# Kernel optimization log

Measured on AMD Instinct MI355X. Metric: run time of the kernel, lower is better.

## Reference

```python
import jax
import jax.numpy as jnp
from jax import lax

D_MODEL = 1024
BATCH = 2
SEQ = 8192
DEPTH = 2

GRID_W = 64
CTX_LEN = 256
EPS = 1e-6

LSTM_HEADS = 4
LSTM_DIM = 128
LSTM_WIDTH = LSTM_HEADS * LSTM_DIM
LSTM_CONV = 5
LSTM_CHUNK = 128

ATTN_HEADS = 8
ATTN_KV_HEADS = 2
ATTN_GROUP = ATTN_HEADS // ATTN_KV_HEADS
ATTN_DIM = 64
ATTN_WINDOW = 128
ATTN_BLOCK = 128
ROPE_BASE = 10000.0

AB_SPLITS = (LSTM_WIDTH, LSTM_WIDTH, LSTM_WIDTH, LSTM_WIDTH, 4 * LSTM_HEADS,
             ATTN_HEADS * ATTN_DIM, ATTN_KV_HEADS * ATTN_DIM, ATTN_KV_HEADS * ATTN_DIM)
AB_IN = sum(AB_SPLITS)
AB_OFFSETS = tuple(sum(AB_SPLITS[:i + 1]) for i in range(len(AB_SPLITS) - 1))
AB_MIX = LSTM_WIDTH + ATTN_HEADS * ATTN_DIM

GM_CHUNK = 128
GM_GROUPS = 8
GM_HALF = 2 * D_MODEL

N_EXPERTS = 16
EC_FACTOR = 2
D_EXPERT = D_MODEL


def rmsnorm(x, g):
    xf = x.astype(jnp.float32)
    y = xf * lax.rsqrt(jnp.mean(xf * xf, axis=-1, keepdims=True) + EPS)
    return (y * g.astype(jnp.float32)).astype(x.dtype)


def layernorm(x, g, b):
    xf = x.astype(jnp.float32)
    mu = jnp.mean(xf, axis=-1, keepdims=True)
    var = jnp.mean(jnp.square(xf - mu), axis=-1, keepdims=True)
    return ((xf - mu) * lax.rsqrt(var + EPS) * g.astype(jnp.float32) + b.astype(jnp.float32)).astype(x.dtype)


def adaln(cond, w, b):
    m = jax.nn.silu(cond) @ w + b
    return jnp.split(m[..., None, :], 6, axis=-1)


def modulate(x, g, shift, scale):
    return rmsnorm(x, g) * (1 + scale) + shift


def axial_rope(n, dim):
    rows = n // GRID_W
    row = jnp.repeat(jnp.arange(rows), GRID_W).astype(jnp.float32)
    col = jnp.tile(jnp.arange(GRID_W), rows).astype(jnp.float32)
    nf = dim // 4
    inv = ROPE_BASE ** (-jnp.arange(nf, dtype=jnp.float32) / nf)
    ang = jnp.concatenate([row[:, None] * inv, col[:, None] * inv], axis=-1)
    return jnp.cos(ang), jnp.sin(ang)


def apply_rope(x, cos, sin):
    x1, x2 = jnp.split(x.astype(jnp.float32), 2, axis=-1)
    c = cos[None, :, None, :]
    s = sin[None, :, None, :]
    return jnp.concatenate([x1 * c - x2 * s, x2 * c + x1 * s], axis=-1).astype(x.dtype)


def centred_depthwise_conv(x, w):
    return lax.conv_general_dilated(
        x, w[:, None, :].astype(x.dtype), window_strides=(1,),
        padding=[(LSTM_CONV // 2, LSTM_CONV // 2)],
        dimension_numbers=('NWC', 'WIO', 'NWC'), feature_group_count=x.shape[-1])


def zero_state(batch):
    return (jnp.zeros((batch, LSTM_HEADS, LSTM_DIM, LSTM_DIM), jnp.float32),
            jnp.zeros((batch, LSTM_HEADS, LSTM_DIM), jnp.float32),
            jnp.zeros((batch, LSTM_HEADS), jnp.float32))


def mlstm_state_update(state, k, v, logi, logf):
    cm, nv, m = state
    b = jnp.cumsum(logf, axis=-1)
    g = b[..., -1]
    w = g[..., None] - b + logi
    m_new = jnp.maximum(g + m, jnp.max(w, axis=-1))
    decay = jnp.exp(g + m - m_new)
    wt = jnp.exp(w - m_new[..., None])
    c_new = decay[..., None, None] * cm + jnp.einsum('bhl,bhlv,bhlk->bhvk', wt, v, k)
    n_new = decay[..., None] * nv + jnp.einsum('bhl,bhlk->bhk', wt, k)
    return (c_new, n_new, m_new)


def mlstm_chunk(state, q, k, v, logi, logf):
    cm, nv, m = state
    length = q.shape[-2]
    b = jnp.cumsum(logf, axis=-1)
    order = jnp.tril(jnp.ones((length, length), bool))
    log_d = jnp.where(order, b[..., :, None] - b[..., None, :] + logi[..., None, :], -jnp.inf)
    log_inter = b + m[..., None]
    m_row = jnp.maximum(log_inter, jnp.max(log_d, axis=-1))
    s = jnp.einsum('bhqd,bhkd->bhqk', q, k) * jnp.exp(log_d - m_row[..., None])
    a = jnp.exp(log_inter - m_row)
    num = jnp.einsum('bhqk,bhkv->bhqv', s, v) + a[..., None] * jnp.einsum('bhvk,bhqk->bhqv', cm, q)
    den = jnp.sum(s, axis=-1) + a * jnp.einsum('bhk,bhqk->bhq', nv, q)
    h = num / jnp.maximum(jnp.abs(den), jnp.exp(-m_row))[..., None]
    return mlstm_state_update(state, k, v, logi, logf), h


def mlstm_scan(q, k, v, logi, logf, state0):
    bsz, heads, n, d = q.shape
    nc = n // LSTM_CHUNK

    def to_chunks(t):
        t = t.reshape(t.shape[:2] + (nc, LSTM_CHUNK) + t.shape[3:])
        return jnp.moveaxis(t, 2, 0)

    state, h = lax.scan(lambda st, xs: mlstm_chunk(st, *xs), state0,
                        tuple(to_chunks(t) for t in (q, k, v, logi, logf)))
    return jnp.moveaxis(h, 0, 2).reshape(bsz, heads, n, d), state


def mlstm_inputs(aq, ak, av, ag, conv_w, gate_b):
    bsz, n, _ = aq.shape
    qk = jax.nn.silu(centred_depthwise_conv(jnp.concatenate([aq, ak], axis=-1), conv_w))
    q, k = jnp.split(qk, 2, axis=-1)
    heads = lambda t: t.reshape(bsz, n, LSTM_HEADS, LSTM_DIM).transpose(0, 2, 1, 3).astype(jnp.float32)
    gates = (ag + gate_b).astype(jnp.float32).reshape(bsz, n, 4, LSTM_HEADS).transpose(2, 0, 3, 1)
    fwd = (gates[0], jax.nn.log_sigmoid(gates[1]))
    bwd = (gates[2], jax.nn.log_sigmoid(gates[3]))
    return heads(q), heads(k) * LSTM_DIM ** -0.5, heads(av), fwd, bwd


def mlstm_output(h, o, g):
    bsz, heads, n, d = h.shape
    h = h.transpose(0, 2, 1, 3)
    h = h * lax.rsqrt(jnp.mean(h * h, axis=-1, keepdims=True) + EPS)
    h = h.reshape(bsz, n, heads * d) * g.astype(jnp.float32)
    return (h * jax.nn.sigmoid(o.astype(jnp.float32))).astype(o.dtype)


def window_attn(q, k, v, kc, vc, sink):
    bsz, n = q.shape[0], q.shape[1]
    nb = n // ATTN_BLOCK
    nctx = kc.shape[1]
    qb = q.reshape(bsz, nb, ATTN_BLOCK, ATTN_KV_HEADS, ATTN_GROUP, ATTN_DIM)

    def windows(t):
        tp = jnp.pad(t, ((0, 0), (ATTN_BLOCK, ATTN_BLOCK), (0, 0), (0, 0)))
        tp = tp.reshape(bsz, nb + 2, ATTN_BLOCK, ATTN_KV_HEADS, ATTN_DIM)
        return jnp.concatenate([tp[:, :-2], tp[:, 1:-1], tp[:, 2:]], axis=2)

    kw, vw = windows(k), windows(v)
    qpos = jnp.arange(nb)[:, None] * ATTN_BLOCK + jnp.arange(ATTN_BLOCK)[None]
    kpos = jnp.arange(nb)[:, None] * ATTN_BLOCK - ATTN_BLOCK + jnp.arange(3 * ATTN_BLOCK)[None]
    valid = ((jnp.abs(qpos[:, :, None] - kpos[:, None, :]) <= ATTN_WINDOW)
             & (kpos[:, None, :] >= 0) & (kpos[:, None, :] < n))
    scale = ATTN_DIM ** -0.5
    s_loc = jnp.einsum('bnqgrd,bnkgd->bngrqk', qb, kw).astype(jnp.float32) * scale
    s_loc = jnp.where(valid[None, :, None, None], s_loc, -jnp.inf)
    s_ctx = jnp.einsum('bnqgrd,bcgd->bngrqc', qb, kc).astype(jnp.float32) * scale
    s_sink = jnp.broadcast_to(sink.reshape(ATTN_KV_HEADS, ATTN_GROUP).astype(jnp.float32)[None, None, :, :, None, None],
                              s_loc.shape[:-1] + (1,))
    p = jax.nn.softmax(jnp.concatenate([s_loc, s_ctx, s_sink], axis=-1), axis=-1).astype(v.dtype)
    w3 = 3 * ATTN_BLOCK
    out = (jnp.einsum('bngrqk,bnkgd->bnqgrd', p[..., :w3], vw)
           + jnp.einsum('bngrqc,bcgd->bnqgrd', p[..., w3:w3 + nctx], vc))
    return out.reshape(bsz, n, ATTN_HEADS * ATTN_DIM)


def context_attn(q, k, v, sink):
    bsz, nctx = q.shape[0], q.shape[1]
    qg = q.reshape(bsz, nctx, ATTN_KV_HEADS, ATTN_GROUP, ATTN_DIM)
    s = jnp.einsum('bqgrd,bkgd->bgrqk', qg, k).astype(jnp.float32) * ATTN_DIM ** -0.5
    s_sink = jnp.broadcast_to(sink.reshape(ATTN_KV_HEADS, ATTN_GROUP).astype(jnp.float32)[None, :, :, None, None],
                              s.shape[:-1] + (1,))
    p = jax.nn.softmax(jnp.concatenate([s, s_sink], axis=-1), axis=-1).astype(v.dtype)
    out = jnp.einsum('bgrqk,bkgd->bqgrd', p[..., :nctx], v)
    return out.reshape(bsz, nctx, ATTN_HEADS * ATTN_DIM)


def mixer_ab(hx, hc, ctx_needed, w_in, conv_w, gate_b, head_g, sink, w_out, cos, sin):
    bsz, n, _ = hx.shape
    nctx = hc.shape[1]
    aqx, akx, avx, aox, agx, bqx, bkx, bvx = jnp.split(hx @ w_in, AB_OFFSETS, axis=-1)
    aqc, akc, avc, aoc, agc, bqc, bkc, bvc = jnp.split(hc @ w_in, AB_OFFSETS, axis=-1)
    rev = lambda t: jnp.flip(t, axis=2)

    qx, kx, vx, fx, bx = mlstm_inputs(aqx, akx, avx, agx, conv_w, gate_b)
    qc, kc, vc, fc, bc = mlstm_inputs(aqc, akc, avc, agc, conv_w, gate_b)
    zero = zero_state(bsz)
    if ctx_needed:
        hcf, st_f = mlstm_scan(qc, kc, vc, fc[0], fc[1], zero)
        hcb, st_b = mlstm_scan(rev(qc), rev(kc), rev(vc), rev(bc[0]), rev(bc[1]), zero)
    else:
        st_f = mlstm_state_update(zero, kc, vc, fc[0], fc[1])
        st_b = mlstm_state_update(zero, rev(kc), rev(vc), rev(bc[0]), rev(bc[1]))
    hxf, _ = mlstm_scan(qx, kx, vx, fx[0], fx[1], st_f)
    hxb, _ = mlstm_scan(rev(qx), rev(kx), rev(vx), rev(bx[0]), rev(bx[1]), st_b)
    a_x = mlstm_output(hxf + rev(hxb), aox, head_g)

    q_lat = apply_rope(bqx.reshape(bsz, n, ATTN_HEADS, ATTN_DIM), cos, sin)
    k_lat = apply_rope(bkx.reshape(bsz, n, ATTN_KV_HEADS, ATTN_DIM), cos, sin)
    v_lat = bvx.reshape(bsz, n, ATTN_KV_HEADS, ATTN_DIM)
    k_ctx = bkc.reshape(bsz, nctx, ATTN_KV_HEADS, ATTN_DIM)
    v_ctx = bvc.reshape(bsz, nctx, ATTN_KV_HEADS, ATTN_DIM)
    b_x = window_attn(q_lat, k_lat, v_lat, k_ctx, v_ctx, sink)

    y_x = jnp.concatenate([a_x, b_x], axis=-1) @ w_out
    y_c = None
    if ctx_needed:
        a_c = mlstm_output(hcf + rev(hcb), aoc, head_g)
        b_c = context_attn(bqc.reshape(bsz, nctx, ATTN_HEADS, ATTN_DIM), k_ctx, v_ctx, sink)
        y_c = jnp.concatenate([a_c, b_c], axis=-1) @ w_out
    return y_x, y_c


def mixer_chunk_gmlp(h, w_in, ln_g, ln_b, w_s, b_s, w_out):
    bsz, n, _ = h.shape
    u, v = jnp.split(jax.nn.gelu(h @ w_in), 2, axis=-1)
    v = layernorm(v, ln_g, ln_b).reshape(bsz, n // GM_CHUNK, GM_CHUNK, GM_GROUPS, GM_HALF // GM_GROUPS)
    v = jnp.einsum('gpq,bnqgc->bnpgc', w_s, v) + b_s.T[None, None, :, :, None]
    return (u * v.reshape(bsz, n, GM_HALF)) @ w_out


def ec_moe(h, w_router, w_gate, w_up, w_down):
    n, d = h.shape[1], h.shape[2]
    cap = max(1, EC_FACTOR * n // N_EXPERTS)
    aff = jax.nn.softmax((h @ w_router).astype(jnp.float32), axis=-1)
    gate, idx = lax.top_k(jnp.swapaxes(aff, 1, 2), cap)
    xe = jax.vmap(lambda hb, ib: hb[ib])(h, idx)
    hid = jax.nn.silu(jnp.einsum('becd,edf->becf', xe, w_gate)) * jnp.einsum('becd,edf->becf', xe, w_up)
# ... rest of the reference not shown
```

## Files before the change

### kernel.hip

```cpp
#include <hip/hip_runtime.h>
#include <hip/hip_cooperative_groups.h>
#include <cstdio>
namespace cg = cooperative_groups;

#define DI __device__ __forceinline__
typedef unsigned short bf16_t;
using bf16x8 = __attribute__((ext_vector_type(8))) short;
using s16x4 = __attribute__((ext_vector_type(4))) short;
using f32x16 = __attribute__((ext_vector_type(16))) float;
#define MFMA(a, b, c) __builtin_amdgcn_mfma_f32_32x32x16_bf16((a), (b), (c), 0, 0, 0)

#ifndef COOP
#define COOP 1
#endif

constexpr int DM = 1024, NBAT = 2, SEQ = 8192, NTOK = NBAT * SEQ, CTXL = 256, NROW = NTOK + NBAT * CTXL;
constexpr int PLD = 2816;
constexpr int NSTEP = 66;
constexpr float EPS = 1e-6f;

constexpr size_t al256(size_t x) { return (x + 255) & ~(size_t)255; }
constexpr size_t O_BAR = 0;
constexpr size_t O_WIN = 16384;
constexpr size_t O_WOUT = O_WIN + al256((size_t)PLD * 1024 * 2);
// ... 389 lines not shown
}

DI void phase_prep2(const Params& p, char* smem) {
  bf16_t* T = (bf16_t*)smem;
  const bf16_t* P = (const bf16_t*)(p.ws + O_P);
  bf16_t* Qc = (bf16_t*)(p.ws + O_QC); bf16_t* Kc = (bf16_t*)(p.ws + O_KC);
  bf16_t* KT = (bf16_t*)(p.ws + O_KT); bf16_t* VT = (bf16_t*)(p.ws + O_VT);
  bf16_t* RQ = (bf16_t*)(p.ws + O_RQ); bf16_t* RK = (bf16_t*)(p.ws + O_RK);
  bf16_t* AVTX = (bf16_t*)(p.ws + O_AVTX); bf16_t* AVTC = (bf16_t*)(p.ws + O_AVTC);
  const int t = tid();
  for (int item = blockIdx.x; item < 132 * 6; item += gridDim.x) {
    const int sc = item / 6, part = item % 6;
    const bool isx = sc < 128;
    const int row0 = sc * 128;
    const int seq_lo = isx ? (sc >> 6) * 8192 : NTOK + ((sc - 128) >> 1) * 256;
    const int seq_hi = seq_lo + (isx ? 8192 : 256);
    if (part < 4) {
      const int h = part;
      const int col8 = t & 15, rsub = t >> 4;
      for (int pass = 0; pass < 3; ++pass) {
        if (pass == 2 && !isx) break;
        const int pcol = (pass == 0 ? 512 : (pass == 1 ? 1024 : 0)) + h * 128 + col8 * 8;
        float cw[5][8];
        if (pass != 1) {
#pragma unroll
          for (int j = 0; j < 5; ++j)
#pragma unroll
            for (int e = 0; e < 8; ++e) cw[j][e] = p.ab_conv_w[j * 1024 + (pass == 0 ? 512 : 0) + h * 128 + col8 * 8 + e];
        }
        for (int i = 0; i < 8; ++i) {
          const int rl = rsub + 16 * i, row = row0 + rl;
          uint4 o;
          if (pass == 1) {
            o = *(const uint4*)(P + (size_t)row * PLD + pcol);
          } else {
            float a[8];
#pragma unroll
            for (int e = 0; e < 8; ++e) a[e] = 0.f;
#pragma unroll
            for (int j = 0; j < 5; ++j) {
              const int rr = row + j - 2;
              if (rr >= seq_lo && rr < seq_hi) {
                const bf16x8 v = *(const bf16x8*)(P + (size_t)rr * PLD + pcol);
#pragma unroll
                for (int e = 0; e < 8; ++e) a[e] += cw[j][e] * bf2f((bf16_t)v[e]);
              }
            }
            const float scl = pass == 0 ? 0.08838834764831845f : 1.f;
#pragma unroll
            for (int e = 0; e < 8; ++e) a[e] = siluf(a[e]) * scl;
            o.x = pack2(a[0], a[1]); o.y = pack2(a[2], a[3]); o.z = pack2(a[4], a[5]); o.w = pack2(a[6], a[7]);
            if (isx) *(uint4*)((pass == 0 ? Kc : Qc) + (size_t)row * 512 + h * 128 + col8 * 8) = o;
          }
          if (pass < 2) *(uint4*)(T + rl * 136 + col8 * 8) = o;
        }
        if (pass < 2) {
          __syncthreads();
          bf16_t* dstT = (pass == 0 ? KT : VT) + (size_t)(sc * 4 + h) * 16384;
          const int d = t & 127, shf = t >> 7;
#pragma unroll
          for (int s8 = 0; s8 < 8; ++s8) {
            const bf16_t* q = T + (shf * 64 + s8 * 8) * 136 + d;
            uint4 o;
            o.x = (unsigned)q[0] | ((unsigned)q[136] << 16); o.y = (unsigned)q[2 * 136] | ((unsigned)q[3 * 136] << 16);
            o.z = (unsigned)q[4 * 136] | ((unsigned)q[5 * 136] << 16); o.w = (unsigned)q[6 * 136] | ((unsigned)q[7 * 136] << 16);
            *(uint4*)(dstT + d * 128 + shf * 64 + s8 * 8) = o;
          }
          __syncthreads();
        }
      }
    } else if (part == 4) {
      if (!isx) continue;
      for (int idx = t; idx < 512; idx += 256) {
        const int rl = idx >> 2, dc = idx & 3, row = row0 + rl, pos = row - seq_lo;
        const float rp = (float)(pos >> 6), cp = (float)(pos & 63);
        float cs[8], sn[8];
#pragma unroll
        for (int e = 0; e < 8; ++e) {
          const int a = dc * 8 + e;
          const float inv = powf(10000.f, -(float)(a & 15) / 16.f);
          const float ang = (a < 16 ? rp : cp) * inv;
          cs[e] = cosf(ang); sn[e] = sinf(ang);
        }
        for (int hq = 0; hq < 8; ++hq) {
          const bf16x8 x1 = *(const bf16x8*)(P + (size_t)row * PLD + 2048 + hq * 64 + dc * 8);
          const bf16x8 x2 = *(const bf16x8*)(P + (size_t)row * PLD + 2048 + hq * 64 + 32 + dc * 8);
          float o1[8], o2[8];
#pragma unroll
          for (int e = 0; e < 8; ++e) {
            const float a = bf2f((bf16_t)x1[e]), b = bf2f((bf16_t)x2[e]);
            o1[e] = (a * cs[e] - b * sn[e]) * 0.125f; o2[e] = (b * cs[e] + a * sn[e]) * 0.125f;
          }
          uint4 u1, u2;
          u1.x = pack2(o1[0], o1[1]); u1.y = pack2(o1[2], o1[3]); u1.z = pack2(o1[4], o1[5]); u1.w = pack2(o1[6], o1[7]);
          u2.x = pack2(o2[0], o2[1]); u2.y = pack2(o2[2], o2[3]); u2.z = pack2(o2[4], o2[5]); u2.w = pack2(o2[6], o2[7]);
          *(uint4*)(RQ + (size_t)row * 512 + hq * 64 + dc * 8) = u1;
          *(uint4*)(RQ + (size_t)row * 512 + hq * 64 + 32 + dc * 8) = u2;
        }
      }
    } else {
      for (int idx = t; idx < 512; idx += 256) {
        const int rl = idx >> 2, dc = idx & 3, row = row0 + rl, pos = row - seq_lo;
        const float rp = (float)(pos >> 6), cp = (float)(pos & 63);
        float cs[8], sn[8];
#pragma unroll
        for (int e = 0; e < 8; ++e) {
          const int a = dc * 8 + e;
          const float inv = powf(10000.f, -(float)(a & 15) / 16.f);
          const float ang = (a < 16 ? rp : cp) * inv;
          cs[e] = isx ? cosf(ang) : 1.f; sn[e] = isx ? sinf(ang) : 0.f;
        }
        for (int g = 0; g < 2; ++g) {
          const bf16x8 x1 = *(const bf16x8*)(P + (size_t)row * PLD + 2560 + g * 64 + dc * 8);
          const bf16x8 x2 = *(const bf16x8*)(P + (size_t)row * PLD + 2560 + g * 64 + 32 + dc * 8);
          float o1[8], o2[8];
#pragma unroll
          for (int e = 0; e < 8; ++e) {
            const float a = bf2f((bf16_t)x1[e]), b = bf2f((bf16_t)x2[e]);
            o1[e] = a * cs[e] - b * sn[e]; o2[e] = b * cs[e] + a * sn[e];
          }
          uint4 u1, u2;
          u1.x = pack2(o1[0], o1[1]); u1.y = pack2(o1[2], o1[3]); u1.z = pack2(o1[4], o1[5]); u1.w = pack2(o1[6], o1[7]);
          u2.x = pack2(o2[0], o2[1]); u2.y = pack2(o2[2], o2[3]); u2.z = pack2(o2[4], o2[5]); u2.w = pack2(o2[6], o2[7]);
          *(uint4*)(RK + (size_t)row * 128 + g * 64 + dc * 8) = u1;
          *(uint4*)(RK + (size_t)row * 128 + g * 64 + 32 + dc * 8) = u2;
        }
      }
      {
        const int col8 = t & 15, rsub = t >> 4;
        for (int i = 0; i < 8; ++i) {
          const int rl = rsub + 16 * i;
          *(uint4*)(T + rl * 136 + col8 * 8) = *(const uint4*)(P + (size_t)(row0 + rl) * PLD + 2688 + col8 * 8);
        }
        __syncthreads();
        const int d = t & 127, shf = t >> 7;
        const int b = isx ? (sc >> 6) : ((sc - 128) >> 1);
        const int pos0 = row0 - seq_lo;
        bf16_t* dst = isx ? AVTX + ((size_t)(b * 2 + (d >> 6)) * 64 + (d & 63)) * 8192 + pos0
                          : AVTC + ((size_t)(b * 2 + (d >> 6)) * 64 + (d & 63)) * 256 + pos0;
#pragma unroll
        for (int s8 = 0; s8 < 8; ++s8) {
          const bf16_t* q = T + (shf * 64 + s8 * 8) * 136 + d;
          uint4 o;
          o.x = (unsigned)q[0] | ((unsigned)q[136] << 16); o.y = (unsigned)q[2 * 136] | ((unsigned)q[3 * 136] << 16);
          o.z = (unsigned)q[4 * 136] | ((unsigned)q[5 * 136] << 16); o.w = (unsigned)q[6 * 136] | ((unsigned)q[7 * 136] << 16);
          *(uint4*)(dst + shf * 64 + s8 * 8) = o;
        }
        __syncthreads();
      }
    }
  }
}

DI void attn_item(const Params& p, int item) {
  const int g = item & 1, qb = (item >> 1) & 255, b = item >> 9;
  int t_ = tid();
  asm volatile("" : "+v"(t_));
  const int t = t_, lane = t & 63, w = t >> 6, r = lane & 31, hh = lane >> 5;
  const int hq = g * 4 + w, q0 = qb * 32;
  const bf16_t* RQ = (const bf16_t*)(p.ws + O_RQ); const bf16_t* RK = (const bf16_t*)(p.ws + O_RK);
  const bf16_t* AVTX = (const bf16_t*)(p.ws + O_AVTX); const bf16_t* AVTC = (const bf16_t*)(p.ws + O_AVTC);
  bf16_t* MIX = (bf16_t*)(p.ws + O_HA);
  const size_t qrow = (size_t)b * 8192 + q0 + r;
  bf16x8 qf[4];
#pragma unroll
  for (int ks = 0; ks < 4; ++ks) qf[ks] = ldfrag(RQ + qrow * 512 + hq * 64 + ks * 16 + hh * 8);
  float m = p.ab_sink[hq], l = hh == 0 ? 1.f : 0.f;
  f32x16 o0 = fzero(), o1 = fzero();
  const int ipos = q0 + r;
  const int lo = q0 - 128 < 0 ? 0 : q0 - 128, hi = q0 + 128 > 8192 - 32 ? 8192 - 32 : q0 + 128;
  const int nloc = ((hi - lo) >> 5) + 1, ntile = nloc + 8;
  const bf16_t* kloc = RK + (size_t)(b * 8192) * 128 + g * 64 + r * 128 + hh * 8;
  const bf16_t* kctx = RK + (size_t)(NTOK + b * 256) * 128 + g * 64 + r * 128 + hh * 8;
  const bf16_t* vloc = AVTX + (size_t)((b * 2 + g) * 64 + r) * 8192 + 4 * hh;
  const bf16_t* vctx = AVTC + (size_t)((b * 2 + g) * 64 + r) * 256 + 4 * hh;
  bf16x8 kf0, kf1, kf2, kf3, vf00, vf01, vf10, vf11;
#define ATT_LOAD(j_, K0, K1, K2, K3, V00, V01, V10, V11) { \
    const bool loc_ = (j_) < nloc; const int k0_ = loc_ ? lo + (j_) * 32 : ((j_) - nloc) * 32; \
    const bf16_t* kb_ = (loc_ ? kloc : kctx) + (size_t)k0_ * 128; \
    const bf16_t* vb_ = (loc_ ? vloc : vctx) + k0_; const int vs_ = (loc_ ? 8192 : 256) * 32; \
    K0 = ldfrag(kb_); K1 = ldfrag(kb_ + 16); K2 = ldfrag(kb_ + 32); K3 = ldfrag(kb_ + 48); \
    V00 = ldfrag2(vb_, vb_ + 8); V01 = ldfrag2(vb_ + 16, vb_ + 24); V10 = ldfrag2(vb_ + vs_, vb_ + vs_ + 8); V11 = ldfrag2(vb_ + vs_ + 16, vb_ + vs_ + 24); }
  ATT_LOAD(0, kf0, kf1, kf2, kf3, vf00, vf01, vf10, vf11)
#pragma unroll 1
  for (int tile = 0; tile < ntile; ++tile) {
    bf16x8 nk0 = kf0, nk1 = kf1, nk2 = kf2, nk3 = kf3, nv00 = vf00, nv01 = vf01, nv10 = vf10, nv11 = vf11;
    if (tile + 1 < ntile) ATT_LOAD(tile + 1, nk0, nk1, nk2, nk3, nv00, nv01, nv10, nv11)
    const bool local = tile < nloc;
    const int k0 = local ? lo + tile * 32 : (tile - nloc) * 32;
    f32x16 s = fzero();
    s = MFMA(kf0, qf[0], s); s = MFMA(kf1, qf[1], s); s = MFMA(kf2, qf[2], s); s = MFMA(kf3, qf[3], s);
    float tmax = -INFINITY;
#pragma unroll
    for (int i = 0; i < 16; ++i) {
      const int dj = ipos - (k0 + crow(i, hh));
      const bool ok = !local || (dj <= 128 && dj >= -128);
      s[i] = ok ? s[i] : -INFINITY;
      tmax = fmaxf(tmax, s[i]);
    }
    tmax = fmaxf(tmax, __shfl_xor(tmax, 32));
    const float mn = fmaxf(m, tmax), corr = __expf(m - mn);
    m = mn; l *= corr;
#pragma unroll
    for (int i = 0; i < 16; ++i) { o0[i] *= corr; o1[i] *= corr; }
#pragma unroll
    for (int i = 0; i < 16; ++i) { s[i] = __expf(s[i] - mn); l += s[i]; }
    const bf16x8 pf0 = pack8(s[0], s[1], s[2], s[3], s[4], s[5], s[6], s[7]);
    const bf16x8 pf1 = pack8(s[8], s[9], s[10], s[11], s[12], s[13], s[14], s[15]);
    o0 = MFMA(vf00, pf0, o0); o1 = MFMA(vf10, pf0, o1);
    o0 = MFMA(vf01, pf1, o0); o1 = MFMA(vf11, pf1, o1);
    kf0 = nk0; kf1 = nk1; kf2 = nk2; kf3 = nk3; vf00 = nv00; vf01 = nv01; vf10 = nv10; vf11 = nv11;
  }
#undef ATT_LOAD
  l += __shfl_xor(l, 32);
  const float inv = 1.f / l;
  bf16_t* dst = MIX + qrow * 1024 + 512 + hq * 64;
#pragma unroll
  for (int q4 = 0; q4 < 4; ++q4) {
    const int d = 8 * q4 + 4 * hh;
    uint2 u;
    u.x = pack2(o0[4 * q4] * inv, o0[4 * q4 + 1] * inv); u.y = pack2(o0[4 * q4 + 2] * inv, o0[4 * q4 + 3] * inv);
    *(uint2*)(dst + d) = u;
    u.x = pack2(o1[4 * q4] * inv, o1[4 * q4 + 1] * inv); u.y = pack2(o1[4 * q4 + 2] * inv, o1[4 * q4 + 3] * inv);
    *(uint2*)(dst + 32 + d) = u;
  }
}

DI void mlstm_local_item(const Params& p, int item, char* smem) {
  float* gs = (float*)smem;
  float* wv = gs + 512;
  float* msc = wv + 256;
  int t_ = tid();
  asm volatile("" : "+v"(t_));
  const int t = t_, lane = t & 63, w = t >> 6, wm = w >> 1, wn = w & 1, r = lane & 31, hh = lane >> 5;
  const int bh = item / NSTEP, nc = item % NSTEP, b = bh >> 2, h = bh & 3;
  const int sc = nc < 2 ? 128 + b * 2 + nc : b * 64 + (nc - 2);
  const int row0 = sc * 128;
  const float* GL = (const float*)(p.ws + O_GL);
  const bf16_t* KT = (const bf16_t*)(p.ws + O_KT) + (size_t)(sc * 4 + h) * 16384;
  const bf16_t* VT = (const bf16_t*)(p.ws + O_VT) + (size_t)(sc * 4 + h) * 16384;
  for (int i = t; i < 512; i += 256) { const int ty = i >> 7, s = i & 127; gs[i] = GL[(size_t)(row0 + s) * 16 + ty * 4 + h]; }
  __syncthreads();
  {
    const int dir = t >> 7, s = t & 127;
    float wval, tot = 0.f;
    if (dir == 0) {
      float bsum = 0.f;
      for (int j = 0; j < 128; ++j) { const float f = gs[128 + j]; tot += f; if (j <= s) bsum += f; }
      wval = tot - bsum + gs[s];
    } else {
      float pre = 0.f;
      for (int j = 0; j < 128; ++j) { const float f = gs[384 + j]; tot += f; if (j < s) pre += f; }
      wval = pre + gs[256 + s];
    }
    wv[dir * 128 + s] = wval;
    if (s == 0) msc[dir] = tot;
  }
  __syncthreads();
  {
    const int dir = t >> 7, s = t & 127;
    float mx = -INFINITY;
    for (int j = 0; j < 128; ++j) mx = fmaxf(mx, wv[dir * 128 + j]);
    const float wval = wv[dir * 128 + s];
    __syncthreads();
    wv[dir * 128 + s] = expf(wval - mx);
    if (s == 0) msc[2 + dir] = mx;
  }
  __syncthreads();
  float* DC = (float*)(p.ws + O_DC);
#pragma unroll 1
  for (int d = 0; d < 2; ++d) {
    f32x16 acc[2][2];
#pragma unroll
    for (int i = 0; i < 2; ++i)
#pragma unroll
      for (int j = 0; j < 2; ++j) acc[i][j] = fzero();
#pragma unroll 2
    for (int ks = 0; ks < 8; ++ks) {
      const bf16x8 ra0 = ldfrag(VT + (wm * 64 + r) * 128 + ks * 16 + hh * 8);
      const bf16x8 ra1 = ldfrag(VT + (wm * 64 + 32 + r) * 128 + ks * 16 + hh * 8);
      const bf16x8 b0 = ldfrag(KT + (wn * 64 + r) * 128 + ks * 16 + hh * 8);
      const bf16x8 b1 = ldfrag(KT + (wn * 64 + 32 + r) * 128 + ks * 16 + hh * 8);
      const float* ww = wv + d * 128 + ks * 16 + hh * 8;
      const bf16x8 a0 = pack8(bf2f((bf16_t)ra0[0]) * ww[0], bf2f((bf16_t)ra0[1]) * ww[1], bf2f((bf16_t)ra0[2]) * ww[2], bf2f((bf16_t)ra0[3]) * ww[3],
                              bf2f((bf16_t)ra0[4]) * ww[4], bf2f((bf16_t)ra0[5]) * ww[5], bf2f((bf16_t)ra0[6]) * ww[6], bf2f((bf16_t)ra0[7]) * ww[7]);
      const bf16x8 a1 = pack8(bf2f((bf16_t)ra1[0]) * ww[0], bf2f((bf16_t)ra1[1]) * ww[1], bf2f((bf16_t)ra1[2]) * ww[2], bf2f((bf16_t)ra1[3]) * ww[3],
                              bf2f((bf16_t)ra1[4]) * ww[4], bf2f((bf16_t)ra1[5]) * ww[5], bf2f((bf16_t)ra1[6]) * ww[6], bf2f((bf16_t)ra1[7]) * ww[7]);
      acc[0][0] = MFMA(a0, b0, acc[0][0]);
      acc[0][1] = MFMA(a0, b1, acc[0][1]);
      acc[1][0] = MFMA(a1, b0, acc[1][0]);
      acc[1][1] = MFMA(a1, b1, acc[1][1]);
    }
    float* dst = DC + ((size_t)(bh * 2 + d) * NSTEP + nc) * 16384;
#pragma unroll
    for (int mi = 0; mi < 2; ++mi)
#pragma unroll
      for (int ni = 0; ni < 2; ++ni)
#pragma unroll
        for (int i = 0; i < 16; ++i)
          dst[(wm * 64 + mi * 32 + crow(i, hh)) * 128 + wn * 64 + ni * 32 + r] = acc[mi][ni][i];
  }
  {
    const int dir = t >> 7, k = t & 127;
    float s = 0.f;
    for (int s8 = 0; s8 < 16; ++s8) {
      const bf16x8 v = ldfrag(KT + k * 128 + s8 * 8);
#pragma unroll
      for (int e = 0; e < 8; ++e) s += wv[dir * 128 + s8 * 8 + e] * bf2f((bf16_t)v[e]);
    }
    ((float*)(p.ws + O_DN))[((size_t)(bh * 2 + dir) * NSTEP + nc) * 128 + k] = s;
    if (k == 0) {
      ((float*)(p.ws + O_GSC))[(bh * 2 + dir) * NSTEP + nc] = msc[dir];
      ((float*)(p.ws + O_MLOC))[(bh * 2 + dir) * NSTEP + nc] = msc[2 + dir];
    }
  }
  __syncthreads();
}

DI int chain_nc(int dir, int i) { return dir == 0 ? i : (i < 2 ? 1 - i : 67 - i); }
template <int DIR>
DI void scan_chain_elems(const float* __restrict__ DCc, bf16_t* __restrict__ CSTc, const float* fa, const float* fb, int e, int epos) {
  float C = 0.f;
#pragma unroll
  for (int blk = 0; blk < 3; ++blk) {
    float v[22];
#pragma unroll
    for (int j = 0; j < 22; ++j) {
      const int i = blk * 22 + j;
      const int nc = DIR == 0 ? i : (i < 2 ? 1 - i : 67 - i);
      v[j] = DCc[(size_t)nc * 16384 + e];
    }
#pragma unroll
    for (int j = 0; j < 22; ++j) {
      const int i = blk * 22 + j;
      const int nc = DIR == 0 ? i : (i < 2 ? 1 - i : 67 - i);
      if (i >= 2) CSTc[(size_t)(nc - 2) * 16384 + epos] = f2bf(C);
      C = fa[i] * C + fb[i] * v[j];
    }
  }
}
DI void phase_scan(const Params& p, char* smem) {
  float* fa = (float*)smem;
  float* fb = fa + 66;
  const float* GSC = (const float*)(p.ws + O_GSC); const float* MLOC = (const float*)(p.ws + O_MLOC);
  const float* DC = (const float*)(p.ws + O_DC); const float* DN = (const float*)(p.ws + O_DN);
  bf16_t* CST = (bf16_t*)(p.ws + O_CST); float* NST = (float*)(p.ws + O_NST); float* MST = (float*)(p.ws + O_MST);
  const int t = tid();
  for (int item = blockIdx.x; item < 16 * 64 + 16; item += gridDim.x) {
    const int chain = item < 1024 ? (item >> 6) : (item - 1024), dir = chain & 1;
    __syncthreads();
    if (t < NSTEP) { const int nc = chain_nc(dir, t); fa[t] = GSC[chain * NSTEP + nc]; fb[t] = MLOC[chain * NSTEP + nc]; }
    __syncthreads();
    if (t == 0) {
      float m = 0.f;
      for (int i = 0; i < NSTEP; ++i) {
        if (i >= 2 && item >= 1024) MST[chain * 64 + chain_nc(dir, i) - 2] = m;
        const float g = fa[i], ml = fb[i];
        const float mn = fmaxf(g + m, ml);
        fa[i] = __expf(g + m - mn); fb[i] = __expf(ml - mn);
        m = mn;
      }
    }
    __syncthreads();
    if (item < 1024) {
      const int e = (item & 63) * 256 + t;
      const int ev = e >> 7, ek = e & 127;
      const int epos = ((((ev >> 5) * 8 + (ek >> 4)) * 64) + ((ek >> 3) & 1) * 32 + (ev & 31)) * 8 + (ek & 7);
      const float* DCc = DC + (size_t)chain * NSTEP * 16384;
      bf16_t* CSTc = CST + (size_t)chain * 64 * 16384;
      if (dir == 0) scan_chain_elems<0>(DCc, CSTc, fa, fb, e, epos);
      else scan_chain_elems<1>(DCc, CSTc, fa, fb, e, epos);
    } else if (t < 128) {
      const int k = t;
      float n = 0.f;
      for (int i = 0; i < NSTEP; ++i) {
        const int nc = chain_nc(dir, i);
        if (i >= 2) NST[((size_t)chain * 64 + (nc - 2)) * 128 + k] = n;
        n = fa[i] * n + fb[i] * DN[((size_t)chain * NSTEP + nc) * 128 + k];
      }
    }
  }
}

DI void mlstm_out_item(const Params& p, int item, char* smem) {
  float* gs = (float*)smem;
  float* bb = gs + 512;
  float* lib = bb + 256;
  float* mrow = lib + 256;
  float* aT = mrow + 256;
  float* nq = aT + 256;
  float* nst = nq + 256;
  char* sK = smem + 8192;
  char* sV = sK + 32768;
  int t_ = tid();
  asm volatile("" : "+v"(t_));
  const int t = t_, lane = t & 63, w = t >> 6, r = lane & 31, hh = lane >> 5;
  const int bh = item >> 6, c = item & 63, b = bh >> 2, h = bh & 3;
  const int sc = b * 64 + c, row0 = sc * 128;
  const float* GL = (const float*)(p.ws + O_GL);
  const bf16_t* Qc = (const bf16_t*)(p.ws + O_QC); const bf16_t* Kc = (const bf16_t*)(p.ws + O_KC);
  const bf16_t* VT = (const bf16_t*)(p.ws + O_VT) + (size_t)(sc * 4 + h) * 16384;
  const bf16_t* P = (const bf16_t*)(p.ws + O_P);
  const float* MST = (const float*)(p.ws + O_MST);
  bf16_t* MIX = (bf16_t*)(p.ws + O_HA);
#pragma unroll
  for (int i = 0; i < 8; ++i) {
    const int q = t + 256 * i, row = q >> 4, cc = q & 15;
    const int so = row * 256 + ((cc ^ (row & 15)) << 4);
    *(uint4*)(sK + so) = *(const uint4*)(Kc + (size_t)(row0 + row) * 512 + h * 128 + cc * 8);
    *(uint4*)(sV + so) = *(const uint4*)(VT + row * 128 + cc * 8);
  }
  for (int i = t; i < 512; i += 256) { const int ty = i >> 7, s = i & 127; gs[i] = GL[(size_t)(row0 + s) * 16 + ty * 4 + h]; }
  {
    const int dir = t >> 7, k = t & 127;
    nst[t] = ((const float*)(p.ws + O_NST))[((size_t)(bh * 2 + dir) * 64 + c) * 128 + k];
  }
  __syncthreads();
  {
    const int dir = t >> 7, s = t & 127;
    float bsum = 0.f;
    if (dir == 0) { for (int j = 0; j <= s; ++j) bsum += gs[128 + j]; }
    else { for (int j = s; j < 128; ++j) bsum += gs[384 + j]; }
    bb[t] = bsum;
    lib[t] = gs[dir * 256 + s] - bsum;
    const bf16_t* qr = Qc + (size_t)(row0 + s) * 512 + h * 128;
    float acc = 0.f;
    for (int k8 = 0; k8 < 16; ++k8) {
      const bf16x8 v = ldfrag(qr + k8 * 8);
#pragma unroll
      for (int e = 0; e < 8; ++e) acc += nst[dir * 128 + k8 * 8 + e] * bf2f((bf16_t)v[e]);
    }
    nq[t] = acc;
  }
  __syncthreads();
  {
    const int dir = t >> 7, s = t & 127;
    float pm = -INFINITY;
    if (dir == 0) { for (int j = 0; j <= s; ++j) pm = fmaxf(pm, lib[j]); }
    else { for (int j = s; j < 128; ++j) pm = fmaxf(pm, lib[128 + j]); }
    const float m_in = MST[(bh * 2 + dir) * 64 + c];
    const float mr = bb[t] + fmaxf(m_in, pm);
    mrow[t] = mr;
    aT[t] = expf(bb[t] + m_in - mr);
  }
  __syncthreads();
  const int tl = w * 32 + r;
  const bf16_t* qrow = Qc + (size_t)(row0 + tl) * 512 + h * 128 + hh * 8;
  bf16x8 qf[8];
#pragma unroll
  for (int ks = 0; ks < 8; ++ks) qf[ks] = ldfrag(qrow + ks * 16);
  const int swz = r & 15;
  const char* kp[8]; const char* vp[16];
#pragma unroll
  for (int ks = 0; ks < 8; ++ks) kp[ks] = sK + r * 256 + (((ks * 2 + hh) ^ swz) << 4);
#pragma unroll
  for (int cc = 0; cc < 16; ++cc) vp[cc] = sV + r * 256 + 8 * hh + ((cc ^ swz) << 4);
  float* Hb = (float*)(p.ws + O_DC) + (size_t)item * 16384 + tl;
  float* Hbh = Hb + 4 * hh * 128;
  f32x16 outa[4];
// ... 258 lines not shown
    for (int ni = 0; ni < 2; ++ni) {
      const int n = nb + ni * 32 + r;
      const float gt = gate[n];
#pragma unroll
      for (int mi = 0; mi < 4; ++mi) {
        const unsigned o0 = (unsigned)(mb + mi * 32 + 4 * hh) * 1024u + (unsigned)n;
#pragma unroll
        for (int q4 = 0; q4 < 4; ++q4) {
          const float b0 = base[o0 + (8 * q4 + 0) * 1024], b1 = base[o0 + (8 * q4 + 1) * 1024], b2 = base[o0 + (8 * q4 + 2) * 1024], b3 = base[o0 + (8 * q4 + 3) * 1024];
          out[o0 + (8 * q4 + 0) * 1024] = b0 + gt * acc[mi][ni][4 * q4];
          out[o0 + (8 * q4 + 1) * 1024] = b1 + gt * acc[mi][ni][4 * q4 + 1];
          out[o0 + (8 * q4 + 2) * 1024] = b2 + gt * acc[mi][ni][4 * q4 + 2];
          out[o0 + (8 * q4 + 3) * 1024] = b3 + gt * acc[mi][ni][4 * q4 + 3];
          __builtin_amdgcn_sched_barrier(0);
        }
      }
    }
  }
};
struct EpiGelu {
  bf16_t* U; bf16_t* GVT; int m0, n0;
  DI void operator()(f32x16 (&acc)[4][2], int mb, int nb, int r, int hh) const {
    if (n0 < 2048) {
#pragma unroll
      for (int mi = 0; mi < 4; ++mi)
#pragma unroll
        for (int ni = 0; ni < 2; ++ni)
#pragma unroll
          for (int i = 0; i < 16; ++i)
            U[(size_t)(m0 + mb + mi * 32 + crow(i, hh)) * 2048 + n0 + nb + ni * 32 + r] = f2bf(geluf(acc[mi][ni][i]));
    } else {
#pragma unroll
      for (int mi = 0; mi < 4; ++mi) {
        const int mrow = m0 + mb + mi * 32;
        const int chunk = mrow >> 7, q0 = mrow & 127;
#pragma unroll
        for (int ni = 0; ni < 2; ++ni) {
          const int cc = n0 - 2048 + nb + ni * 32 + r;
          bf16_t* d = GVT + ((size_t)chunk * 2048 + cc) * 128 + q0 + 4 * hh;
#pragma unroll
          for (int q4 = 0; q4 < 4; ++q4) {
            uint2 u;
            u.x = pack2(geluf(acc[mi][ni][4 * q4]), geluf(acc[mi][ni][4 * q4 + 1]));
            u.y = pack2(geluf(acc[mi][ni][4 * q4 + 2]), geluf(acc[mi][ni][4 * q4 + 3]));
            *(uint2*)(d + 8 * q4) = u;
          }
        }
      }
    }
  }
};
struct EpiSwiglu {
  bf16_t* hid;
  DI void operator()(f32x16 (&acc)[4][2], int mb, int nb, int r, int hh) const {
    const int f = (nb >> 1) + r;
#pragma unroll
    for (int mi = 0; mi < 4; ++mi)
#pragma unroll
      for (int i = 0; i < 16; ++i) {
        const float gv = acc[mi][0][i], uv = acc[mi][1][i];
        hid[(size_t)(mb + mi * 32 + crow(i, hh)) * 1024 + f] = f2bf(siluf(gv) * uv);
      }
  }
};
DI void phase_moe1(const Params& p, char* smem) {
  const bf16_t* HA = (const bf16_t*)(p.ws + O_HA); const bf16_t* WGU = (const bf16_t*)(p.ws + O_MGU);
  const int* IDX = (const int*)(p.ws + O_IDX); bf16_t* HID = (bf16_t*)(p.ws + O_HID);
  const int t = tid(), lrow = t >> 3, lcol = (t & 7) * 8;
  for (TileWalk tw(128 * 16, smem); tw.valid(); tw.next()) {
    int mg, nt; tw.get(8, 8, 2, mg, nt);
    const int e = mg >> 3, b = (mg >> 2) & 1, mt = mg & 3, be = b * 16 + e;
    unsigned aoff[8];
#pragma unroll
    for (int i = 0; i < 8; ++i) aoff[i] = (unsigned)IDX[be * 1024 + mt * 256 + lrow + 32 * i] * 1024u + (unsigned)lcol;
    gemm_tile<false>(HA + (size_t)b * 8192 * 1024, aoff, WGU + ((size_t)e * 2048 + nt * 128) * 1024, (unsigned)lrow * 1024u + (unsigned)lcol, 1024, smem,
              EpiSwiglu{HID + ((size_t)be * 1024 + mt * 256) * 1024 + nt * 64});
  }
}
DI void phase_moe2(const Params& p, int layer, char* smem) {
  const bf16_t* HID = (const bf16_t*)(p.ws + O_HID); const bf16_t* WD = (const bf16_t*)(p.ws + O_MD);
  const int t = tid(), lrow = t >> 3, lcol = (t & 7) * 8;
  for (TileWalk tw(128 * 8, smem); tw.valid(); tw.next()) {
    int mg, nt; tw.get(8, 8, 1, mg, nt);
    const int e = mg >> 3, b = (mg >> 2) & 1, mt = mg & 3, be = b * 16 + e;
    unsigned aoff[8];
#pragma unroll
    for (int i = 0; i < 8; ++i) aoff[i] = (unsigned)(lrow + 32 * i) * 1024u + (unsigned)lcol;
    gemm_tile<true>(HID + ((size_t)be * 1024 + mt * 256) * 1024, aoff, WD + ((size_t)e * 1024 + nt * 128) * 1024, (unsigned)lrow * 1024u + (unsigned)lcol, 1024, smem,
              EpiBf16{(bf16_t*)(p.ws + O_YE) + ((size_t)be * 1024 + mt * 256) * 1024 + nt * 128, 1024});
  }
}

DI void phase_final(const Params& p) {
  const int t = tid(), lane = t & 63, w = t >> 6;
  for (int row = blockIdx.x * 4 + w; row < NTOK; row += gridDim.x * 4) {
    float* src = p.out + (size_t)row * 1024;
    float4 xv[4]; float ss = 0.f;
#pragma unroll
    for (int i = 0; i < 4; ++i) xv[i] = *(const float4*)(src + (i * 64 + lane) * 4);
    {
      float4 ca[4];
      moe_combine_row(p, row, lane, ca);
      const float* g2 = (const float*)(p.ws + O_MODV) + (1 * 3 + (row >> 13)) * 6144 + 5 * 1024;
#pragma unroll
      for (int i = 0; i < 4; ++i) {
        const float4 gg = *(const float4*)(g2 + (i * 64 + lane) * 4);
        xv[i].x += gg.x * ca[i].x; xv[i].y += gg.y * ca[i].y; xv[i].z += gg.z * ca[i].z; xv[i].w += gg.w * ca[i].w;
      }
    }
#pragma unroll
    for (int i = 0; i < 4; ++i) ss += xv[i].x * xv[i].x + xv[i].y * xv[i].y + xv[i].z * xv[i].z + xv[i].w * xv[i].w;
    ss = wsum(ss);
    const float rstd = rsqrtf(ss * (1.f / 1024.f) + EPS);
#pragma unroll
    for (int i = 0; i < 4; ++i) {
      const int col = (i * 64 + lane) * 4;
      const float4 g4 = *(const float4*)(p.final_norm_g + col);
      float4 y; y.x = xv[i].x * rstd * g4.x; y.y = xv[i].y * rstd * g4.y; y.z = xv[i].z * rstd * g4.z; y.w = xv[i].w * rstd * g4.w;
      *(float4*)(src + col) = y;
    }
  }
}

constexpr int NPHASE = 22;
DI void run_phase(const Params& p, int ph, char* smem) {
  const float* modv = (const float*)(p.ws + O_MODV);
  switch (ph) {
#if !defined(ONLY) || ONLY == 0
    case 0:
      phase_adaln(p, smem);
      __syncthreads();
      tconv(p.ab_w_in, 2832, 2832, 1024, 1, 0, (bf16_t*)(p.ws + O_WIN), 0, 1, smem);
      tconv(p.ab_w_out, 1024, 1024, 1024, 1, 0, (bf16_t*)(p.ws + O_WOUT), 0, 0, smem);
      tconv(p.gm_w_in, 4096, 4096, 1024, 1, 0, (bf16_t*)(p.ws + O_GMIN), 0, 0, smem);
      tconv(p.gm_w_out, 1024, 1024, 2048, 1, 0, (bf16_t*)(p.ws + O_GMOUT), 0, 0, smem);
      tconv_moe(p, 0, smem);
      break;
#endif
#if !defined(ONLY) || ONLY == 1
    case 1: phase_modulate<1, false>(p, 0, 0, smem); break;
#endif
#if !defined(ONLY) || ONLY == 2
    case 2:
      gemm_dense((const bf16_t*)(p.ws + O_HA), (const bf16_t*)(p.ws + O_WIN), NROW, PLD, 1024, 6, 11, smem,
                 [&](int m0, int n0) { return EpiBf16{(bf16_t*)(p.ws + O_P) + (size_t)m0 * PLD + n0, PLD}; });
      break;
#endif
#if !defined(ONLY) || ONLY == 3
    case 3: phase_prep2(p, smem); break;
#endif
#if !defined(ONLY) || ONLY == 4
    case 4:
      for (int item = blockIdx.x; item < 1024 + 8 * NSTEP; item += gridDim.x) {
        if (item < 1024) attn_item(p, item); else mlstm_local_item(p, item - 1024, smem);
      }
      break;
#endif
#if !defined(ONLY) || ONLY == 5
    case 5: phase_scan(p, smem); break;
#endif
#if !defined(ONLY) || ONLY == 6
    case 6:
      for (int item = blockIdx.x; item < 512; item += gridDim.x) mlstm_out_item(p, item, smem);
      break;
#endif
#if !defined(ONLY) || ONLY == 7
    case 7:
      gemm_dense((const bf16_t*)(p.ws + O_HA), (const bf16_t*)(p.ws + O_WOUT), NTOK, 1024, 1024, 8, 8, smem,
                 [&](int m0, int n0) {
                   return EpiRes{p.out + (size_t)m0 * 1024 + n0, p.x + (size_t)m0 * 1024 + n0, modv + (0 * 3 + (m0 >> 13)) * 6144 + 2 * 1024 + n0};
                 });
      break;
#endif
#if !defined(ONLY) || ONLY == 8
    case 8: phase_modulate<2, false>(p, 0, 1, smem); break;
#endif
#if !defined(ONLY) || ONLY == 9
    case 9: phase_topk(p, smem); break;
#endif
#if !defined(ONLY) || ONLY == 10
    case 10: phase_moe1(p, smem); break;
#endif
#if !defined(ONLY) || ONLY == 11
    case 11: phase_moe2(p, 0, smem); break;
#endif
#if !defined(ONLY) || ONLY == 12
    case 12:
      phase_modulate<0, true>(p, 1, 0, smem);
      __syncthreads();
      tconv_moe(p, 1, smem);
      break;
#endif
#if !defined(ONLY) || ONLY == 13
    case 13:
      gemm_dense((const bf16_t*)(p.ws + O_HA), (const bf16_t*)(p.ws + O_GMIN), NTOK, 4096, 1024, 8, 8, smem,
                 [&](int m0, int n0) { return EpiGelu{(bf16_t*)(p.ws + O_U), (bf16_t*)(p.ws + O_GVT), m0, n0}; });
      break;
#endif
#if !defined(ONLY) || ONLY == 14
    case 14: phase_stats(p, smem); break;
#endif
#if !defined(ONLY) || ONLY == 15
    case 15: phase_spatial(p, smem); break;
#endif
#if !defined(ONLY) || ONLY == 16
    case 16:
      gemm_dense((const bf16_t*)(p.ws + O_UV), (const bf16_t*)(p.ws + O_GMOUT), NTOK, 1024, 2048, 8, 8, smem,
                 [&](int m0, int n0) {
                   return EpiRes{p.out + (size_t)m0 * 1024 + n0, p.out + (size_t)m0 * 1024 + n0, modv + (1 * 3 + (m0 >> 13)) * 6144 + 2 * 1024 + n0};
                 });
      break;
#endif
#if !defined(ONLY) || ONLY == 17
    case 17: phase_modulate<2, false>(p, 1, 1, smem); break;
#endif
#if !defined(ONLY) || ONLY == 18
    case 18: phase_topk(p, smem); break;
#endif
#if !defined(ONLY) || ONLY == 19
    case 19: phase_moe1(p, smem); break;
#endif
#if !defined(ONLY) || ONLY == 20
    case 20: phase_moe2(p, 1, smem); break;
#endif
#if !defined(ONLY) || ONLY == 21
    case 21: phase_final(p); break;
#endif
    default: break;
  }
}

#define XB_TMO      128
#define XB_XCNT(j)  (256  + 64 * (j))
#define XB_XSUB(j)  (1280 + 64 * (j))
#define XB_XGEN(j)  (2304 + 64 * (j))
#define XB_TOP      3328
#define XB_TOPGEN   3392
#define XCD_BAR_WORDS 3456
#define XB_SPIN_CAP (1u << 18)
#define LAS __attribute__((address_space(3)))
DI unsigned xb_ld(unsigned* p) { return __hip_atomic_load(p, __ATOMIC_RELAXED, __HIP_MEMORY_SCOPE_AGENT); }
DI unsigned xb_add(unsigned* p, unsigned v) { return __hip_atomic_fetch_add(p, v, __ATOMIC_RELAXED, __HIP_MEMORY_SCOPE_AGENT); }
DI unsigned xb_xcc_id() { return (unsigned)__builtin_amdgcn_s_getreg((3 << 11) | 20) & 0xFu; }
#define XB_SPIN(cond, bar) do { unsigned _sp = 0; while (cond) { __builtin_amdgcn_s_sleep(1); \
    if ((++_sp & 255u) == 0u) { if (xb_ld(&(bar)[XB_TMO])) break; if (_sp > XB_SPIN_CAP) { atomicAdd(&(bar)[XB_TMO], 1u); break; } } } } while (0)
struct XcdBarrier { unsigned* bar; unsigned x; volatile LAS unsigned* st; };
DI XcdBarrier xcd_barrier_post(unsigned* bar, volatile LAS unsigned* st) {
  XcdBarrier b; b.bar = bar; b.x = xb_xcc_id(); b.st = st;
  if (threadIdx.x == 0) st[3] = xb_add(&bar[XB_XCNT(b.x)], 1u);
  return b;
}
DI void xcd_barrier_complete(unsigned* bar, unsigned x, unsigned& nloc, unsigned& nx, unsigned& sbefore) {
  const unsigned G = gridDim.x * gridDim.y * gridDim.z;
  unsigned sum, cnt, mine, sp = 0u, sb = 0u;
  for (;;) {
    sum = 0u; cnt = 0u; mine = 0u; sb = 0u;
#pragma unroll
    for (unsigned j = 0; j < 16; ++j) { const unsigned c = xb_ld(&bar[XB_XCNT(j)]); sum += c; cnt += (c > 0u) ? 1u : 0u; mine = (j == x) ? c : mine; sb += (j < x) ? c : 0u; }
    if (sum == G) break;
    __builtin_amdgcn_s_sleep(1);
    if ((++sp & 255u) == 0u) { if (xb_ld(&bar[XB_TMO])) break; if (sp > XB_SPIN_CAP) { atomicAdd(&bar[XB_TMO], 1u); break; } }
  }
  nloc = mine > 0u ? mine : 1u; nx = cnt > 0u ? cnt : 1u; sbefore = sb;
}
DI void xcd_barrier(const XcdBarrier& b) {
  asm volatile("s_waitcnt vmcnt(0)" ::: "memory");
  __syncthreads();
  if (threadIdx.x == 0) {
    unsigned* bar = b.bar;
    __builtin_amdgcn_s_waitcnt(0);
    unsigned nloc = b.st[0], nx = b.st[1];
    if (nloc == 0u) { unsigned sbf; xcd_barrier_complete(bar, b.x, nloc, nx, sbf); b.st[0] = nloc; b.st[1] = nx; b.st[2] = sbf; }
    const unsigned old = xb_add(&bar[XB_XSUB(b.x)], 1u);
    const unsigned gen = old / nloc;
    if (old + 1u == (gen + 1u) * nloc) {
      __builtin_amdgcn_fence(__ATOMIC_RELEASE, "agent");
      asm volatile("s_waitcnt vmcnt(0)" ::: "memory");
      const unsigned og = xb_add(&bar[XB_TOP], 1u);
      const unsigned tg = og / nx;
      if (og + 1u == (tg + 1u) * nx) xb_add(&bar[XB_TOPGEN], 1u);
      else XB_SPIN(xb_ld(&bar[XB_TOPGEN]) == tg, bar);
      __builtin_amdgcn_fence(__ATOMIC_ACQUIRE, "agent");
      xb_add(&bar[XB_XGEN(b.x)], 1u);
      asm volatile("s_waitcnt vmcnt(0)" ::: "memory");
    } else {
      XB_SPIN(xb_ld(&bar[XB_XGEN(b.x)]) == gen, bar);
      __builtin_amdgcn_fence(__ATOMIC_ACQUIRE, "agent");
      asm volatile("s_waitcnt vmcnt(0)" ::: "memory");
    }
  }
  __syncthreads();
}

DI Params kargs() {
  Params P{};
#if defined(__HIP_DEVICE_COMPILE__)
  typedef const unsigned long long __attribute__((address_space(4))) CU;
  CU* q = (CU*)__builtin_amdgcn_kernarg_segment_ptr();
  asm volatile("" : "+s"(q));
#define GP(T, i) ((T*)(T __attribute__((address_space(1)))*)(q[i]))
  P.x = GP(const float, 0);
  P.c = GP(const float, 1);
  P.ctx = GP(const float, 2);
  P.c_ctx = GP(const float, 3);
  P.w_mod = GP(const float, 4);
  P.b_mod = GP(const float, 5);
  P.norm_mix_g = GP(const float, 6);
// ... 81 lines not shown
```

Measured before the change: 2.076 ms.

## Stage attention K/V tiles and mLSTM K/V chunks through shared memory

The attention item now loads each 32-key K and V tile cooperatively once per block into double-buffered padded LDS, and all four waves read their MFMA fragments from there. Before, each wave fetched the same K/V fragments from global memory on its own. The mLSTM local item copies its K and V chunk into XOR-swizzled LDS once and reads both GEMM and the key-sum loop from it, replacing repeated global fragment loads. The cost is a block-wide barrier per attention tile and extra LDS use, which could lower occupancy or serialize the waves.

```diff
diff --git a/kernel.hip b/kernel.hip
--- a/kernel.hip
+++ b/kernel.hip
@@ -565,7 +565,7 @@
   }
 }
 
-DI void attn_item(const Params& p, int item) {
+DI void attn_item(const Params& p, int item, char* smem) {
   const int g = item & 1, qb = (item >> 1) & 255, b = item >> 9;
   int t_ = tid();
   asm volatile("" : "+v"(t_));
@@ -583,26 +583,31 @@
   const int ipos = q0 + r;
   const int lo = q0 - 128 < 0 ? 0 : q0 - 128, hi = q0 + 128 > 8192 - 32 ? 8192 - 32 : q0 + 128;
   const int nloc = ((hi - lo) >> 5) + 1, ntile = nloc + 8;
-  const bf16_t* kloc = RK + (size_t)(b * 8192) * 128 + g * 64 + r * 128 + hh * 8;
-  const bf16_t* kctx = RK + (size_t)(NTOK + b * 256) * 128 + g * 64 + r * 128 + hh * 8;
-  const bf16_t* vloc = AVTX + (size_t)((b * 2 + g) * 64 + r) * 8192 + 4 * hh;
-  const bf16_t* vctx = AVTC + (size_t)((b * 2 + g) * 64 + r) * 256 + 4 * hh;
-  bf16x8 kf0, kf1, kf2, kf3, vf00, vf01, vf10, vf11;
-#define ATT_LOAD(j_, K0, K1, K2, K3, V00, V01, V10, V11) { \
-    const bool loc_ = (j_) < nloc; const int k0_ = loc_ ? lo + (j_) * 32 : ((j_) - nloc) * 32; \
-    const bf16_t* kb_ = (loc_ ? kloc : kctx) + (size_t)k0_ * 128; \
-    const bf16_t* vb_ = (loc_ ? vloc : vctx) + k0_; const int vs_ = (loc_ ? 8192 : 256) * 32; \
-    K0 = ldfrag(kb_); K1 = ldfrag(kb_ + 16); K2 = ldfrag(kb_ + 32); K3 = ldfrag(kb_ + 48); \
-    V00 = ldfrag2(vb_, vb_ + 8); V01 = ldfrag2(vb_ + 16, vb_ + 24); V10 = ldfrag2(vb_ + vs_, vb_ + vs_ + 8); V11 = ldfrag2(vb_ + vs_ + 16, vb_ + vs_ + 24); }
-  ATT_LOAD(0, kf0, kf1, kf2, kf3, vf00, vf01, vf10, vf11)
+  bf16_t* sKt = (bf16_t*)smem;
+  bf16_t* sVt = sKt + 2 * 32 * 72;
+  const bf16_t* kloc = RK + (size_t)(b * 8192) * 128 + g * 64 + (t >> 3) * 128 + (t & 7) * 8;
+  const bf16_t* kctx = RK + (size_t)(NTOK + b * 256) * 128 + g * 64 + (t >> 3) * 128 + (t & 7) * 8;
+  const bf16_t* vloc = AVTX + (size_t)((b * 2 + g) * 64 + (t >> 2)) * 8192 + (t & 3) * 8;
+  const bf16_t* vctx = AVTC + (size_t)((b * 2 + g) * 64 + (t >> 2)) * 256 + (t & 3) * 8;
+  const int skoff = (t >> 3) * 72 + (t & 7) * 8, svoff = (t >> 2) * 40 + (t & 3) * 8;
+  uint4 gk, gv;
+#define ATT_LOAD(j_) { const bool loc_ = (j_) < nloc; const int k0_ = loc_ ? lo + (j_) * 32 : ((j_) - nloc) * 32; \
+    gk = *(const uint4*)((loc_ ? kloc : kctx) + (size_t)k0_ * 128); gv = *(const uint4*)((loc_ ? vloc : vctx) + k0_); }
+  ATT_LOAD(0)
+  __syncthreads();
+  *(uint4*)(sKt + skoff) = gk; *(uint4*)(sVt + svoff) = gv;
+  __syncthreads();
 #pragma unroll 1
   for (int tile = 0; tile < ntile; ++tile) {
-    bf16x8 nk0 = kf0, nk1 = kf1, nk2 = kf2, nk3 = kf3, nv00 = vf00, nv01 = vf01, nv10 = vf10, nv11 = vf11;
-    if (tile + 1 < ntile) ATT_LOAD(tile + 1, nk0, nk1, nk2, nk3, nv00, nv01, nv10, nv11)
+    const int cur = tile & 1;
+    if (tile + 1 < ntile) ATT_LOAD(tile + 1)
     const bool local = tile < nloc;
     const int k0 = local ? lo + tile * 32 : (tile - nloc) * 32;
+    const bf16_t* kt = sKt + cur * 32 * 72 + r * 72 + hh * 8;
+    const bf16_t* vt = sVt + cur * 64 * 40 + r * 40 + 4 * hh;
     f32x16 s = fzero();
-    s = MFMA(kf0, qf[0], s); s = MFMA(kf1, qf[1], s); s = MFMA(kf2, qf[2], s); s = MFMA(kf3, qf[3], s);
+#pragma unroll
+    for (int ks = 0; ks < 4; ++ks) s = MFMA(*(const bf16x8*)(kt + ks * 16), qf[ks], s);
     float tmax = -INFINITY;
 #pragma unroll
     for (int i = 0; i < 16; ++i) {
@@ -620,9 +625,12 @@
     for (int i = 0; i < 16; ++i) { s[i] = __expf(s[i] - mn); l += s[i]; }
     const bf16x8 pf0 = pack8(s[0], s[1], s[2], s[3], s[4], s[5], s[6], s[7]);
     const bf16x8 pf1 = pack8(s[8], s[9], s[10], s[11], s[12], s[13], s[14], s[15]);
-    o0 = MFMA(vf00, pf0, o0); o1 = MFMA(vf10, pf0, o1);
-    o0 = MFMA(vf01, pf1, o0); o1 = MFMA(vf11, pf1, o1);
-    kf0 = nk0; kf1 = nk1; kf2 = nk2; kf3 = nk3; vf00 = nv00; vf01 = nv01; vf10 = nv10; vf11 = nv11;
+    o0 = MFMA(ldfrag2(vt, vt + 8), pf0, o0);
+    o1 = MFMA(ldfrag2(vt + 32 * 40, vt + 32 * 40 + 8), pf0, o1);
+    o0 = MFMA(ldfrag2(vt + 16, vt + 24), pf1, o0);
+    o1 = MFMA(ldfrag2(vt + 32 * 40 + 16, vt + 32 * 40 + 24), pf1, o1);
+    if (tile + 1 < ntile) { *(uint4*)(sKt + (cur ^ 1) * 32 * 72 + skoff) = gk; *(uint4*)(sVt + (cur ^ 1) * 64 * 40 + svoff) = gv; }
+    __syncthreads();
   }
 #undef ATT_LOAD
   l += __shfl_xor(l, 32);
@@ -652,6 +660,15 @@
   const float* GL = (const float*)(p.ws + O_GL);
   const bf16_t* KT = (const bf16_t*)(p.ws + O_KT) + (size_t)(sc * 4 + h) * 16384;
   const bf16_t* VT = (const bf16_t*)(p.ws + O_VT) + (size_t)(sc * 4 + h) * 16384;
+  char* sK = smem + 8192;
+  char* sV = sK + 32768;
+#pragma unroll
+  for (int i = 0; i < 8; ++i) {
+    const int q = t + 256 * i, row = q >> 4, cc = q & 15;
+    const int so = row * 256 + ((cc ^ (row & 15)) << 4);
+    *(uint4*)(sK + so) = *(const uint4*)(KT + row * 128 + cc * 8);
+    *(uint4*)(sV + so) = *(const uint4*)(VT + row * 128 + cc * 8);
+  }
   for (int i = t; i < 512; i += 256) { const int ty = i >> 7, s = i & 127; gs[i] = GL[(size_t)(row0 + s) * 16 + ty * 4 + h]; }
   __syncthreads();
   {
@@ -690,10 +707,11 @@
       for (int j = 0; j < 2; ++j) acc[i][j] = fzero();
 #pragma unroll 2
     for (int ks = 0; ks < 8; ++ks) {
-      const bf16x8 ra0 = ldfrag(VT + (wm * 64 + r) * 128 + ks * 16 + hh * 8);
-      const bf16x8 ra1 = ldfrag(VT + (wm * 64 + 32 + r) * 128 + ks * 16 + hh * 8);
-      const bf16x8 b0 = ldfrag(KT + (wn * 64 + r) * 128 + ks * 16 + hh * 8);
-      const bf16x8 b1 = ldfrag(KT + (wn * 64 + 32 + r) * 128 + ks * 16 + hh * 8);
+      const int xo = ((ks * 2 + hh) ^ (r & 15)) << 4;
+      const bf16x8 ra0 = *(const bf16x8*)(sV + (wm * 64 + r) * 256 + xo);
+      const bf16x8 ra1 = *(const bf16x8*)(sV + (wm * 64 + 32 + r) * 256 + xo);
+      const bf16x8 b0 = *(const bf16x8*)(sK + (wn * 64 + r) * 256 + xo);
+      const bf16x8 b1 = *(const bf16x8*)(sK + (wn * 64 + 32 + r) * 256 + xo);
       const float* ww = wv + d * 128 + ks * 16 + hh * 8;
       const bf16x8 a0 = pack8(bf2f((bf16_t)ra0[0]) * ww[0], bf2f((bf16_t)ra0[1]) * ww[1], bf2f((bf16_t)ra0[2]) * ww[2], bf2f((bf16_t)ra0[3]) * ww[3],
                               bf2f((bf16_t)ra0[4]) * ww[4], bf2f((bf16_t)ra0[5]) * ww[5], bf2f((bf16_t)ra0[6]) * ww[6], bf2f((bf16_t)ra0[7]) * ww[7]);
@@ -717,7 +735,7 @@
     const int dir = t >> 7, k = t & 127;
     float s = 0.f;
     for (int s8 = 0; s8 < 16; ++s8) {
-      const bf16x8 v = ldfrag(KT + k * 128 + s8 * 8);
+      const bf16x8 v = *(const bf16x8*)(sK + k * 256 + ((s8 ^ (k & 15)) << 4));
 #pragma unroll
       for (int e = 0; e < 8; ++e) s += wv[dir * 128 + s8 * 8 + e] * bf2f((bf16_t)v[e]);
     }
@@ -1282,7 +1300,7 @@
 #if !defined(ONLY) || ONLY == 4
     case 4:
       for (int item = blockIdx.x; item < 1024 + 8 * NSTEP; item += gridDim.x) {
-        if (item < 1024) attn_item(p, item); else mlstm_local_item(p, item - 1024, smem);
+        if (item < 1024) attn_item(p, item, smem); else mlstm_local_item(p, item - 1024, smem);
       }
       break;
 #endif
```

New measurement: 2.028 ms. 2.3% less time.
